# Optimization experiments

Measured on AMD Instinct MI355X. Metric: run time of the kernel, lower is better.

## Reference

```python
"""Two layers of a conditioned hybrid decoder trunk (Hymba-style parallel head groups).

Each layer (macaron, pre-RMSNorm, adaLN shift/scale/gate from the conditioning vector c):
  h = h + 1/2 * gate1 * SwiGLU_1(mod1(RMSNorm(h)))
  h = h + gate2 * W_out[ SGU_heads(P) || DilatedAttn_heads(P) ],  P = mod2(RMSNorm(h)) @ W_in
  h = h + 1/2 * gate3 * SwiGLU_2(mod3(RMSNorm(h)))
followed by one final RMSNorm.

Mixer A: chunked causal spatial gating unit (gMLP): u * (tril(W_s) v + b) inside 128-position chunks, 4 heads of 128 channels.
Mixer B: causal LongNet mixture of dilated sliding-window attentions, 8 heads of 64 with rotary; each head runs the
(window, dilation) patterns (128,1), (512,4), (2048,16) on residue-class subsequences (keys gathered by stride) and the
branch outputs are combined weighted by their softmax denominators.

Inputs: x (BATCH, SEQ, D_MODEL), c (BATCH, D_MODEL), per-layer stacked weights. Output: (BATCH, SEQ, D_MODEL).
"""
import math
import jax, jax.numpy as jnp
from jax import lax

D_MODEL = 1024
BATCH = 8
SEQ = 4096
DEPTH = 2

MIX_WIDTH = D_MODEL
SGU_WIDTH = MIX_WIDTH // 2
SGU_HEADS = 4
SGU_HEAD_DIM = SGU_WIDTH // SGU_HEADS
CHUNK = 128
ATT_WIDTH = MIX_WIDTH - SGU_WIDTH
ATT_HEADS = 8
ATT_HEAD_DIM = ATT_WIDTH // ATT_HEADS
DILATED_PATTERNS = ((128, 1), (512, 4), (2048, 16))
ATT_BLOCK = 128
ROPE_THETA = 10000.0
D_FF = 2816
IN_WIDTH = 2 * SGU_WIDTH + 3 * ATT_WIDTH
N_ADA = 9
EPS = 1e-6


def rmsnorm(x, g):
    xf = x.astype(jnp.float32)
    y = xf * lax.rsqrt(jnp.mean(xf * xf, axis=-1, keepdims=True) + EPS)
    return (y * g.astype(jnp.float32)).astype(x.dtype)


def modulate(h, shift, scale):
    return h * (1.0 + scale[:, None, :]) + shift[:, None, :]


def swiglu(y, w_gate, w_up, w_down):
    return (jax.nn.silu(y @ w_gate) * (y @ w_up)) @ w_down


def rope_tables(S, dh, dtype):
    inv = ROPE_THETA ** (-jnp.arange(0, dh, 2, dtype=jnp.float32) / dh)
    ang = jnp.arange(S, dtype=jnp.float32)[:, None] * inv[None, :]
    ang = jnp.concatenate([ang, ang], axis=-1)
    return jnp.cos(ang)[:, None, :].astype(dtype), jnp.sin(ang)[:, None, :].astype(dtype)


def apply_rope(t, cos, sin):
    half = t.shape[-1] // 2
    rot = jnp.concatenate([-t[..., half:], t[..., :half]], axis=-1)
    return t * cos + rot * sin


def spatial_gating(u, v, ln_g, ln_b, w_s, b_s):
    """Chunked causal gMLP spatial gating. u, v: (B,S,H,dh); w_s: (H,CHUNK,CHUNK); b_s: (H,CHUNK)."""
    B, S, H, dh = u.shape
    u = jax.nn.gelu(u)
    v = jax.nn.gelu(v)
    vf = v.astype(jnp.float32)
    mu = jnp.mean(vf, axis=-1, keepdims=True)
    var = jnp.mean(jnp.square(vf - mu), axis=-1, keepdims=True)
    vn = ((vf - mu) * lax.rsqrt(var + EPS)).astype(v.dtype) * ln_g + ln_b
    vc = vn.reshape(B, S // CHUNK, CHUNK, H, dh)
    causal = jnp.tril(jnp.ones((CHUNK, CHUNK), dtype=bool))
    ws = jnp.where(causal[None], w_s, jnp.zeros_like(w_s))
    z = jnp.einsum('hij,bnjhc->bnihc', ws, vc) + b_s.T[None, None, :, :, None]
    return u * z.reshape(B, S, H, dh)


def dilated_branch(q, k, v, window, dil):
    """Causal dilated sliding-window attention: query t attends t - i*dil, i = 0..window//dil.
    q,k,v: (B,S,H,dh). Returns output (B,S,H,dh) f32 and log-sum-exp (B,S,H) f32."""
    B, S, H, dh = q.shape
    n_back = window // dil
    span = dil * ATT_BLOCK
    S_pad = -(-S // span) * span
    L = S_pad // dil
    nb = L // ATT_BLOCK

    def to_blocks(t):
        t = jnp.pad(t, ((0, 0), (0, S_pad - S), (0, 0), (0, 0)))
        t = t.reshape(B, L, dil, H, dh).transpose(0, 2, 3, 1, 4)
        return t.reshape(B, dil, H, nb, ATT_BLOCK, dh)

    def with_prev(t):
        prev = jnp.concatenate([jnp.zeros_like(t[:, :, :, :1]), t[:, :, :, :-1]], axis=3)
        return jnp.concatenate([prev, t], axis=4)

    qb = to_blocks(q)
    kk = with_prev(to_blocks(k))
    vv = with_prev(to_blocks(v))
    s = jnp.einsum('brhnqd,brhnkd->brhnqk', qb, kk,
                   preferred_element_type=jnp.float32) * (1.0 / math.sqrt(dh))
    qi = jnp.arange(ATT_BLOCK)[:, None]
    ki = jnp.arange(2 * ATT_BLOCK)[None, :]
    diff = qi + ATT_BLOCK - ki
    band = (diff >= 0) & (diff <= n_back)
    valid = (jnp.arange(nb)[:, None, None] > 0) | (ki[None] >= ATT_BLOCK)
    mask = band[None] & valid
    s = jnp.where(mask, s, -jnp.inf)
    m = jnp.max(s, axis=-1, keepdims=True)
    p = jnp.exp(s - m)
    den = jnp.sum(p, axis=-1, keepdims=True)
    o = jnp.einsum('brhnqk,brhnkd->brhnqd', p, vv.astype(jnp.float32)) / den
    lse = (m + jnp.log(den))[..., 0]
    o = o.reshape(B, dil, H, L, dh).transpose(0, 3, 1, 2, 4).reshape(B, S_pad, H, dh)[:, :S]
    lse = lse.reshape(B, dil, H, L).transpose(0, 3, 1, 2).reshape(B, S_pad, H)[:, :S]
    return o, lse


def dilated_mixture(q, k, v):
    outs, lses = [], []
    for window, dil in DILATED_PATTERNS:
        o, lse = dilated_branch(q, k, v, window, dil)
        outs.append(o)
        lses.append(lse)
    w = jax.nn.softmax(jnp.stack(lses, axis=0), axis=0)
    o = jnp.sum(w[..., None] * jnp.stack(outs, axis=0), axis=0)
    return o.astype(q.dtype)


def setup_inputs(seed: int = 0) -> dict:
    key = jax.random.key(seed)
    ks = jax.random.split(key, 20)
    f32 = jnp.float32
    nrm = lambda k, shape, scale: jax.random.normal(k, shape, f32) * scale
    return {
        "x": nrm(ks[0], (BATCH, SEQ, D_MODEL), 1.0),
        "c": nrm(ks[1], (BATCH, D_MODEL), 1.0),
        "ada_w": nrm(ks[2], (DEPTH, D_MODEL, N_ADA * D_MODEL), D_MODEL ** -0.5),
        "ada_b": nrm(ks[3], (DEPTH, N_ADA * D_MODEL), 0.02),
        "norm_g": 1.0 + nrm(ks[4], (DEPTH, 3, D_MODEL), 0.02),
        "ffn1_wg": nrm(ks[5], (DEPTH, D_MODEL, D_FF), D_MODEL ** -0.5),
        "ffn1_wu": nrm(ks[6], (DEPTH, D_MODEL, D_FF), D_MODEL ** -0.5),
        "ffn1_wd": nrm(ks[7], (DEPTH, D_FF, D_MODEL), D_FF ** -0.5),
        "ffn2_wg": nrm(ks[8], (DEPTH, D_MODEL, D_FF), D_MODEL ** -0.5),
        "ffn2_wu": nrm(ks[9], (DEPTH, D_MODEL, D_FF), D_MODEL ** -0.5),
        "ffn2_wd": nrm(ks[10], (DEPTH, D_FF, D_MODEL), D_FF ** -0.5),
        "w_in": nrm(ks[11], (DEPTH, D_MODEL, IN_WIDTH), D_MODEL ** -0.5),
        "sgu_ln_g": 1.0 + nrm(ks[12], (DEPTH, SGU_HEADS, SGU_HEAD_DIM), 0.02),
        "sgu_ln_b": nrm(ks[13], (DEPTH, SGU_HEADS, SGU_HEAD_DIM), 0.02),
        "sgu_w": nrm(ks[14], (DEPTH, SGU_HEADS, CHUNK, CHUNK), CHUNK ** -0.5),
        "sgu_b": 1.0 + nrm(ks[15], (DEPTH, SGU_HEADS, CHUNK), 0.02),
        "w_out": nrm(ks[16], (DEPTH, MIX_WIDTH, D_MODEL), MIX_WIDTH ** -0.5),
        "final_g": 1.0 + nrm(ks[17], (D_MODEL,), 0.02),
    }


def reference(x, c, ada_w, ada_b, norm_g, ffn1_wg, ffn1_wu, ffn1_wd, ffn2_wg, ffn2_wu, ffn2_wd,
              w_in, sgu_ln_g, sgu_ln_b, sgu_w, sgu_b, w_out, final_g):
    B, S, D = x.shape
    cos, sin = rope_tables(S, ATT_HEAD_DIM, x.dtype)
    c_act = jax.nn.silu(c)
    h = x
    for l in range(DEPTH):
        mod = c_act @ ada_w[l] + ada_b[l]
        sh1, sc1, g1, sh2, sc2, g2, sh3, sc3, g3 = jnp.split(mod, N_ADA, axis=-1)

        y = modulate(rmsnorm(h, norm_g[l, 0]), sh1, sc1)
        h = h + 0.5 * g1[:, None, :] * swiglu(y, ffn1_wg[l], ffn1_wu[l], ffn1_wd[l])

        y = modulate(rmsnorm(h, norm_g[l, 1]), sh2, sc2)
        proj = y @ w_in[l]
        u_a, v_a, q_b, k_b, v_b = jnp.split(
            proj, [SGU_WIDTH, 2 * SGU_WIDTH, 2 * SGU_WIDTH + ATT_WIDTH, 2 * SGU_WIDTH + 2 * ATT_WIDTH], axis=-1)
        u_a = u_a.reshape(B, S, SGU_HEADS, SGU_HEAD_DIM)
        v_a = v_a.reshape(B, S, SGU_HEADS, SGU_HEAD_DIM)
        out_a = spatial_gating(u_a, v_a, sgu_ln_g[l], sgu_ln_b[l], sgu_w[l], sgu_b[l])
        q_b = apply_rope(q_b.reshape(B, S, ATT_HEADS, ATT_HEAD_DIM), cos, sin)
        k_b = apply_rope(k_b.reshape(B, S, ATT_HEADS, ATT_HEAD_DIM), cos, sin)
        v_b = v_b.reshape(B, S, ATT_HEADS, ATT_HEAD_DIM)
        out_b = dilated_mixture(q_b, k_b, v_b)
        mixed = jnp.concatenate([out_a.reshape(B, S, SGU_WIDTH), out_b.reshape(B, S, ATT_WIDTH)], axis=-1)
        h = h + g2[:, None, :] * (mixed @ w_out[l])

        y = modulate(rmsnorm(h, norm_g[l, 2]), sh3, sc3)
        h = h + 0.5 * g3[:, None, :] * swiglu(y, ffn2_wg[l], ffn2_wu[l], ffn2_wd[l])
    return rmsnorm(h, final_g)
```

## Files before the change

kernel.hip:

```cpp
#include <hip/hip_runtime.h>
#include <hip/hip_cooperative_groups.h>
#include <cstdio>
namespace cg = cooperative_groups;

#define LAS __attribute__((address_space(3)))
#define DI __device__ __forceinline__
typedef unsigned short bf16_t;
typedef short bf16x8 __attribute__((ext_vector_type(8)));
typedef short s16x4 __attribute__((ext_vector_type(4)));
typedef float f32x4 __attribute__((ext_vector_type(4)));
typedef float f32x2 __attribute__((ext_vector_type(2)));
typedef float f32x16 __attribute__((ext_vector_type(16)));
typedef unsigned u32x4 __attribute__((ext_vector_type(4)));
typedef unsigned u32x2 __attribute__((ext_vector_type(2)));

constexpr int DM = 1024, NB = 8, SEQ = 4096, MTOK = NB * SEQ, FF = 2816, INW = 2560, NADA = 9;
constexpr int NTHR = 512;
constexpr float EPS = 1e-6f;

constexpr size_t SZ_UP = (size_t)2 * FF * DM * 2;
constexpr size_t SZ_DN = (size_t)DM * FF * 2;
constexpr size_t SZ_IN = (size_t)INW * DM * 2;
constexpr size_t SZ_OUT = (size_t)DM * DM * 2;
constexpr size_t WS_UP = 0;
// ... 95 lines not shown
        const char* nA = has_next ? (const char*)g.A + (size_t)nxt.pm * tstep : cA; const char* nB = has_next ? (const char*)g.Bt + (size_t)nxt.pn * tstep : cB;
        for (int t = 0; t < nt; t += 2) {
            const bool last = (t == nt - 2);
            const char* a1 = cA + (size_t)(t + 1) * kstep;
            const char* a2 = last ? nA : cA + (size_t)(t + 2) * kstep; const char* b2 = last ? nB : cB + (size_t)(t + 2) * kstep;
            const char* a3 = a2 + kstep; const char* b3 = b2 + kstep;
            PG8_LDB(B0, 0, 0); PG8_SCHED; PG8_LDA(At, 0, 0); PG8_STAGE(PG8_SA(1, 1), a1 + hstep, voffA);
            PG8_WAIT_L(8); PG8_BAR; PG8_WAIT_L(0); PG8_MMA(0, 0, At, B0); PG8_BAR; PG8_SCHED;
            PG8_LDB(B1, 0, 1); PG8_STAGE(PG8_SB(0, 0), b2, voffB);
            PG8_BAR; PG8_WAIT_L(0); PG8_MMA(0, 1, At, B1); PG8_BAR;
            PG8_LDA(At, 0, 1); PG8_STAGE(PG8_SA(0, 0), a2, voffA);
            PG8_BAR; PG8_WAIT_L(0); PG8_MMA(1, 0, At, B0); PG8_BAR; PG8_SCHED;
            PG8_STAGE(PG8_SB(0, 1), b2 + hstep, voffB);
            PG8_WAIT_V(6); PG8_BAR; PG8_MMA(1, 1, At, B1); PG8_BAR;
            PG8_LDB(B0, 1, 0); PG8_SCHED; PG8_LDA(At, 1, 0); PG8_STAGE(PG8_SA(0, 1), a2 + hstep, voffA);
            PG8_WAIT_L(8); PG8_BAR; PG8_WAIT_L(0); PG8_MMA(0, 0, At, B0); PG8_BAR; PG8_SCHED;
            PG8_LDB(B1, 1, 1); PG8_STAGE(PG8_SB(1, 0), b3, voffB);
            PG8_BAR; PG8_WAIT_L(0); PG8_MMA(0, 1, At, B1); PG8_BAR;
            PG8_LDA(At, 1, 1); PG8_STAGE(PG8_SA(1, 0), a3, voffA);
            PG8_BAR; PG8_WAIT_L(0); PG8_MMA(1, 0, At, B0); PG8_BAR; PG8_SCHED;
            PG8_STAGE(PG8_SB(1, 1), b3 + hstep, voffB);
            PG8_WAIT_V(6); PG8_BAR; PG8_MMA(1, 1, At, B1); PG8_BAR;
        }
        E(acc, cur, wr, wc, fr, fq);
        if (!has_next) break;
#pragma unroll
        for (int a = 0; a < 2; ++a)
#pragma unroll
            for (int b = 0; b < 2; ++b)
#pragma unroll
                for (int m = 0; m < 4; ++m)
#pragma unroll
                    for (int n = 0; n < 2; ++n) acc[a][b][m][n] = (f32x4){0.f, 0.f, 0.f, 0.f};
        cur = nxt; cA = nA; cB = nB; ++ui;
    }
    PG8_WAIT_V(0);
    if (wr == 0) PG8_BAR;
    PG8_BAR;
#undef PG8_SA
#undef PG8_SB
#undef PG8_STAGE
#undef PG8_LDA
#undef PG8_LDB
#undef PG8_MMA
#undef PG8_WAIT_V
#undef PG8_WAIT_L
#undef PG8_BAR
#undef PG8_SCHED
}
}

struct EpiSwiglu {
    static constexpr bool PERM = true;
    bf16_t* G; const float* ssq; const float* bias;
    DI void operator()(const f32x4 (&acc)[2][2][4][2], const pg8::Unit& u, int wr, int wc, int fr, int fq) const {
        const int row0 = u.pm * 256 + wr * 64 + fr, col0 = u.pn * 128 + wc * 32 + 8 * fq, b = (u.pm * 256) / SEQ;
        const float* bp = bias + (size_t)b * (2 * FF) + u.pn * 256 + wc * 32 + 8 * fq;
        const f32x4 bg0 = *(const f32x4*)bp, bg1 = *(const f32x4*)(bp + 4), bu0 = *(const f32x4*)(bp + 128), bu1 = *(const f32x4*)(bp + 132);
        float sq[8];
#pragma unroll
        for (int i = 0; i < 8; ++i) sq[i] = ssq[row0 + (i >> 2) * 128 + (i & 3) * 16];
#pragma unroll
        for (int ai = 0; ai < 2; ++ai)
#pragma unroll
            for (int m = 0; m < 4; ++m) {
                bf16_t* rowp = G + (size_t)(row0 + ai * 128 + m * 16) * FF + col0;
                const float rstd = rsqrtf(sq[ai * 4 + m] * (1.0f / DM) + EPS);
                const f32x4 g0 = acc[ai][0][m][0] * rstd + bg0, g1 = acc[ai][0][m][1] * rstd + bg1, u0 = acc[ai][1][m][0] * rstd + bu0, u1 = acc[ai][1][m][1] * rstd + bu1;
                u32x4 w;
                w.x = cvt_pk_bf16(silu_f(g0[0]) * u0[0], silu_f(g0[1]) * u0[1]); w.y = cvt_pk_bf16(silu_f(g0[2]) * u0[2], silu_f(g0[3]) * u0[3]);
                w.z = cvt_pk_bf16(silu_f(g1[0]) * u1[0], silu_f(g1[1]) * u1[1]); w.w = cvt_pk_bf16(silu_f(g1[2]) * u1[2], silu_f(g1[3]) * u1[3]);
                *(u32x4*)rowp = w;
            }
    }
};
struct EpiResid {
    static constexpr bool PERM = true;
    const bf16_t* hin; bf16_t* hout; const float* gate;
    bf16_t* ynext; float* ssqn; const float* gnext; const float* scnext;
    float gscale, pad_;
    DI void operator()(const f32x4 (&acc)[2][2][4][2], const pg8::Unit& u, int wr, int wc, int fr, int fq) const {
        const int row0 = u.pm * 256 + wr * 64 + fr, col0 = u.pn * 256 + wc * 32 + 8 * fq, b = (u.pm * 256) / SEQ;
        const bool has_y = ynext != nullptr;
        f32x4 gv[2][2], gm[2][2];
#pragma unroll
        for (int bj = 0; bj < 2; ++bj)
#pragma unroll
            for (int n = 0; n < 2; ++n) {
                gv[bj][n] = *(const f32x4*)(gate + (size_t)b * (NADA * DM) + col0 + bj * 128 + n * 4) * gscale;
                gm[bj][n] = *(const f32x4*)(gnext + col0 + bj * 128 + n * 4) * (*(const f32x4*)(scnext + (size_t)b * (NADA * DM) + col0 + bj * 128 + n * 4) + 1.0f);
            }
        u32x4 hb[3][2];
#pragma unroll
        for (int r = 0; r < 3; ++r) { const size_t off = (size_t)(row0 + r * 16) * DM + col0;
#pragma unroll
          for (int bj = 0; bj < 2; ++bj) hb[r][bj] = *(const u32x4*)(hin + off + bj * 128); }
#pragma unroll
        for (int it = 0; it < 8; ++it) {
            const int ai = it >> 2, m = it & 3;
            const size_t off = (size_t)(row0 + ai * 128 + m * 16) * DM + col0;
            u32x4 wh[2], wy[2]; float rs = 0.f;
#pragma unroll
            for (int bj = 0; bj < 2; ++bj) {
                const u32x4 q = hb[it % 3][bj];
                f32x4 h0 = {__uint_as_float(q.x << 16), __uint_as_float(q.x & 0xffff0000u), __uint_as_float(q.y << 16), __uint_as_float(q.y & 0xffff0000u)};
                f32x4 h1 = {__uint_as_float(q.z << 16), __uint_as_float(q.z & 0xffff0000u), __uint_as_float(q.w << 16), __uint_as_float(q.w & 0xffff0000u)};
                h0 += gv[bj][0] * acc[ai][bj][m][0]; h1 += gv[bj][1] * acc[ai][bj][m][1];
                rs += h0[0] * h0[0] + h0[1] * h0[1] + h0[2] * h0[2] + h0[3] * h0[3] + h1[0] * h1[0] + h1[1] * h1[1] + h1[2] * h1[2] + h1[3] * h1[3];
                wh[bj].x = cvt_pk_bf16(h0[0], h0[1]); wh[bj].y = cvt_pk_bf16(h0[2], h0[3]); wh[bj].z = cvt_pk_bf16(h1[0], h1[1]); wh[bj].w = cvt_pk_bf16(h1[2], h1[3]);
                const f32x4 a0 = h0 * gm[bj][0], a1 = h1 * gm[bj][1];
                wy[bj].x = cvt_pk_bf16(a0[0], a0[1]); wy[bj].y = cvt_pk_bf16(a0[2], a0[3]); wy[bj].z = cvt_pk_bf16(a1[0], a1[1]); wy[bj].w = cvt_pk_bf16(a1[2], a1[3]);
            }
            __builtin_amdgcn_sched_barrier(0);
            if (it < 5) { const size_t off2 = (size_t)(row0 + ((it + 3) >> 2) * 128 + ((it + 3) & 3) * 16) * DM + col0;
#pragma unroll
                for (int bj = 0; bj < 2; ++bj) hb[it % 3][bj] = *(const u32x4*)(hin + off2 + bj * 128); }
            __builtin_amdgcn_sched_barrier(0);
#pragma unroll
            for (int bj = 0; bj < 2; ++bj) {
                *(u32x4*)(hout + off + bj * 128) = wh[bj];
                if (has_y) *(u32x4*)(ynext + off + bj * 128) = wy[bj];
            }
            rs += __shfl_xor(rs, 16); rs += __shfl_xor(rs, 32);
            if (fq == 0) (void)__hip_atomic_fetch_add(ssqn + row0 + ai * 128 + m * 16, rs, __ATOMIC_RELAXED, __HIP_MEMORY_SCOPE_AGENT);
        }
    }
};
struct EpiIn {
    static constexpr bool PERM = true;
    bf16_t* P; const float* rope; const float* ssq; const float* bias;
    DI void operator()(const f32x4 (&acc)[2][2][4][2], const pg8::Unit& u, int wr, int wc, int fr, int fq) const {
        const int row0 = u.pm * 256 + wr * 64 + fr, col0 = u.pn * 256 + wc * 32 + 8 * fq, kind = u.pn >> 1, b = (u.pm * 256) / SEQ;
        const int i0 = 16 * (wc & 1) + 4 * fq;
        const bool is_rope = (kind == 2 || kind == 3);
        const float* bp = bias + (size_t)b * INW + col0;
        const f32x4 bv00 = *(const f32x4*)bp, bv01 = *(const f32x4*)(bp + 4), bv10 = *(const f32x4*)(bp + 128), bv11 = *(const f32x4*)(bp + 132);
        float sq[8];
#pragma unroll
        for (int i = 0; i < 8; ++i) sq[i] = ssq[row0 + (i >> 2) * 128 + (i & 3) * 16];
        const float qs = (kind == 2) ? 0.125f * 1.4426950409f : 1.0f;
        f32x4 cs0 = {1.f, 0.f, 1.f, 0.f}, cs1 = {1.f, 0.f, 1.f, 0.f};
        if (is_rope) { const f32x4* rp = (const f32x4*)(rope + ((size_t)(row0 & (SEQ - 1)) * 32 + i0) * 2); cs0 = rp[0]; cs1 = rp[1]; }
#pragma unroll
        for (int it = 0; it < 8; ++it) {
            const int ai = it >> 2, m = it & 3;
            const int row = row0 + ai * 128 + m * 16;
            bf16_t* rowp = P + (size_t)row * INW + col0;
            const float rstd = rsqrtf(sq[it] * (1.0f / DM) + EPS);
            f32x4 cn0 = cs0, cn1 = cs1;
            if (is_rope && it < 7) { const int row2 = row0 + ((it + 1) >> 2) * 128 + ((it + 1) & 3) * 16;
                const f32x4* rp = (const f32x4*)(rope + ((size_t)(row2 & (SEQ - 1)) * 32 + i0) * 2); cn0 = rp[0]; cn1 = rp[1]; }
            __builtin_amdgcn_sched_barrier(0);
#pragma unroll
            for (int bj = 0; bj < 2; ++bj) {
                f32x4 v0 = acc[ai][bj][m][0] * rstd + (bj ? bv10 : bv00), v1 = acc[ai][bj][m][1] * rstd + (bj ? bv11 : bv01);
                if (kind <= 1) {
#pragma unroll
                    for (int j = 0; j < 4; ++j) { v0[j] = gelu_tanh_f(v0[j]); v1[j] = gelu_tanh_f(v1[j]); }
                } else if (kind <= 3) {
#pragma unroll
                    for (int j = 0; j < 4; ++j) { const float cj = (j < 2 ? cs0 : cs1)[(j & 1) * 2], sj = (j < 2 ? cs0 : cs1)[(j & 1) * 2 + 1];
                        const float x1 = v0[j], x2 = v1[j]; v0[j] = (x1 * cj - x2 * sj) * qs; v1[j] = (x2 * cj + x1 * sj) * qs; }
                }
                u32x4 w; w.x = cvt_pk_bf16(v0[0], v0[1]); w.y = cvt_pk_bf16(v0[2], v0[3]); w.z = cvt_pk_bf16(v1[0], v1[1]); w.w = cvt_pk_bf16(v1[2], v1[3]);
                *(u32x4*)(rowp + bj * 128) = w;
            }
            cs0 = cn0; cs1 = cn1;
        }
    }
};

DI void tr_tile(const float* src, int ld_src, int srccol0, int k0, bf16_t* dst, int ld_dst, int n0, bool rperm, LAS float* tile, int tid) {
#pragma unroll
    for (int i = 0; i < 2; ++i) {
        const int idx = tid + i * NTHR, row = idx >> 4, c4 = idx & 15;
        const f32x4 v = *(const f32x4*)(src + (size_t)(k0 + row) * ld_src + srccol0 + c4 * 4);
        LAS float* t = tile + row * 65 + c4 * 4; t[0] = v[0]; t[1] = v[1]; t[2] = v[2]; t[3] = v[3];
    }
    __syncthreads();
    const int p = tid >> 3, kc = (tid & 7) * 8;
    const int pp = rperm ? (4 * (p >> 3) + (p & 3) + 32 * ((p >> 2) & 1)) : p;
    float v[8];
#pragma unroll
    for (int j = 0; j < 8; ++j) v[j] = tile[(kc + j) * 65 + pp];
    u32x4 w; w.x = cvt_pk_bf16(v[0], v[1]); w.y = cvt_pk_bf16(v[2], v[3]); w.z = cvt_pk_bf16(v[4], v[5]); w.w = cvt_pk_bf16(v[6], v[7]);
    *(u32x4*)(dst + (size_t)(n0 + p) * ld_dst + k0 + kc) = w;
    __syncthreads();
}

constexpr int IT_MOD = 288;
constexpr int IT_ROPE = 256, IT_SGUW = 256;
constexpr int T_UP = 88 * 16, T_DN = 16 * 44, T_IN = 40 * 16, T_OUT = 16 * 16;
constexpr int IT_UP0 = IT_MOD + IT_ROPE + IT_SGUW, IT_DN0 = IT_UP0 + 4 * T_UP, IT_IN0 = IT_DN0 + 4 * T_DN, IT_OUT0 = IT_IN0 + 2 * T_IN, IT_END = IT_OUT0 + 2 * T_OUT;

DI void prelude_phase(const Params& p, LAS unsigned char* lds, int tid) {
    unsigned char* ws = p.ws;
    for (int it = blockIdx.x; it < IT_END; it += gridDim.x) {
        if (it < IT_MOD) {
            const int l = it / 144, cb = it % 144;
            LAS float* s = (LAS float*)lds; LAS float* red = (LAS float*)(lds + 32768);
            for (int i = tid; i < NB * DM; i += NTHR) s[i] = silu_f(p.c[i]);
            __syncthreads();
            const int cp = tid & 31, kg = tid >> 5;
            float a[8][2];
#pragma unroll
            for (int b = 0; b < 8; ++b) { a[b][0] = 0.f; a[b][1] = 0.f; }
            const float* w = p.ada_w + (size_t)l * DM * (NADA * DM) + (size_t)(kg * 64) * (NADA * DM) + cb * 64 + cp * 2;
// ... 82 lines not shown
        } else { const int r2 = ri - 4 * 2 * FF, l = r2 / INW, n = r2 % INW;
            bt = (const bf16_t*)(ws + WS_IN + (size_t)l * SZ_IN) + (size_t)n * DM; sh = mod + (size_t)l * 8 * (NADA * DM) + 3 * DM;
            outp = (float*)(ws + WS_BIN) + (size_t)l * 8 * INW + n; bstride = INW; }
        float w[16];
#pragma unroll
        for (int i = 0; i < 2; ++i) { const u32x4 q = *(const u32x4*)(bt + lane * 16 + 8 * i);
#pragma unroll
            for (int k = 0; k < 4; ++k) { w[8 * i + 2 * k] = __uint_as_float(q[k] << 16); w[8 * i + 2 * k + 1] = __uint_as_float(q[k] & 0xffff0000u); } }
        float res = 0.f;
#pragma unroll
        for (int b = 0; b < 8; ++b) {
            float d = 0.f;
#pragma unroll
            for (int i = 0; i < 4; ++i) { const f32x4 sv = *(const f32x4*)(sh + (size_t)b * (NADA * DM) + lane * 16 + 4 * i); d += sv[0] * w[4 * i] + sv[1] * w[4 * i + 1] + sv[2] * w[4 * i + 2] + sv[3] * w[4 * i + 3]; }
            d = wave_sum(d);
            res = (lane == b) ? d : res;
        }
        if (lane < 8) outp[(size_t)lane * bstride] = res;
    }
}
DI void final_norm_phase(const bf16_t* h, float* out, const float* g, const float* ssq, int tid) {
    tid = launder_v(tid);
    const int wave = tid >> 6, lane = tid & 63;
    for (int row = blockIdx.x * 8 + wave; row < MTOK; row += gridDim.x * 8) {
        const float rstd = rsqrtf(ssq[row] * (1.0f / DM) + EPS);
#pragma unroll
        for (int i = 0; i < 2; ++i) {
            const int col = i * 512 + lane * 8;
            const u32x4 q = *(const u32x4*)(h + (size_t)row * DM + col);
            const f32x4 g0 = *(const f32x4*)(g + col), g1 = *(const f32x4*)(g + col + 4);
            const f32x4 h0 = {__uint_as_float(q.x << 16), __uint_as_float(q.x & 0xffff0000u), __uint_as_float(q.y << 16), __uint_as_float(q.y & 0xffff0000u)};
            const f32x4 h1 = {__uint_as_float(q.z << 16), __uint_as_float(q.z & 0xffff0000u), __uint_as_float(q.w << 16), __uint_as_float(q.w & 0xffff0000u)};
            *(f32x4*)(out + (size_t)row * DM + col) = h0 * rstd * g0; *(f32x4*)(out + (size_t)row * DM + col + 4) = h1 * rstd * g1;
        }
    }
}

#define MFMA32(a, b, c) __builtin_amdgcn_mfma_f32_32x32x16_bf16((a), (b), (c), 0, 0, 0)
DI bf16x8 pack8(const f32x16& x, int s) {
    u32x4 p; p.x = cvt_pk_bf16(x[8 * s], x[8 * s + 1]); p.y = cvt_pk_bf16(x[8 * s + 2], x[8 * s + 3]); p.z = cvt_pk_bf16(x[8 * s + 4], x[8 * s + 5]); p.w = cvt_pk_bf16(x[8 * s + 6], x[8 * s + 7]);
    return __builtin_bit_cast(bf16x8, p);
}

DI void sgu_item(const Params& p, int l, int item, LAS unsigned char* lds, int tid) {
    tid = launder_v(tid); unsigned char* wsl = launder_p(p.ws);
    const bf16_t* P = (const bf16_t*)(wsl + WS_PG); bf16_t* mixed = (bf16_t*)(wsl + WS_MIX);
    const int b = item >> 7, rem = item & 127, chunk = rem >> 2, hh = rem & 3;
    const size_t T0 = (size_t)b * SEQ + chunk * 128;
    {
        const int j = tid >> 2, qd = tid & 3;
        const bf16_t* vp = P + (T0 + j) * INW + 512 + 128 * hh + 32 * qd;
        float v[32];
#pragma unroll
        for (int i = 0; i < 4; ++i) { const u32x4 w = *(const u32x4*)(vp + 8 * i);
#pragma unroll
            for (int k = 0; k < 4; ++k) { v[8 * i + 2 * k] = __uint_as_float(w[k] << 16); v[8 * i + 2 * k + 1] = __uint_as_float(w[k] & 0xffff0000u); } }
        float sum = 0.f;
#pragma unroll
        for (int i = 0; i < 32; ++i) sum += v[i];
        sum += __shfl_xor(sum, 1); sum += __shfl_xor(sum, 2);
        const float mu = sum * (1.0f / 128.0f);
        float sq = 0.f;
#pragma unroll
        for (int i = 0; i < 32; ++i) { const float d = v[i] - mu; sq += d * d; }
        sq += __shfl_xor(sq, 1); sq += __shfl_xor(sq, 2);
        const float rstd = rsqrtf(sq * (1.0f / 128.0f) + EPS);
        const float* lg = p.sgu_ln_g + ((size_t)l * 4 + hh) * 128 + 32 * qd; const float* lb = p.sgu_ln_b + ((size_t)l * 4 + hh) * 128 + 32 * qd;
#pragma unroll
        for (int i = 0; i < 32; ++i) { const float o = (v[i] - mu) * rstd * lg[i] + lb[i]; *(LAS bf16_t*)(lds + (32 * qd + i) * 272 + j * 2) = f2bf(o); }
    }
    __syncthreads();
    {
        const int wave = __builtin_amdgcn_readfirstlane(tid >> 6), lane = tid & 63, r = lane & 31, h = lane >> 5;
        const int c0 = 32 * (wave & 3);
        const bf16_t* Wsb = (const bf16_t*)(wsl + WS_SGUW) + ((size_t)l * 4 + hh) * 128 * 128;
#pragma unroll
        for (int q = 0; q < 2; ++q) {
            const int itile = (wave < 4) ? (q ? 3 : 0) : (q ? 2 : 1), i0 = 32 * itile;
            f32x16 acc;
#pragma unroll
            for (int i = 0; i < 16; ++i) acc[i] = 0.f;
            const bf16_t* wrow = Wsb + (size_t)(i0 + r) * 128 + 8 * h;
            const LAS unsigned char* arow = lds + (c0 + r) * 272 + 16 * h;
            for (int ks = 0; ks < 2 * (itile + 1); ++ks) {
                const bf16x8 af = *(const LAS bf16x8*)(arow + ks * 32);
                const bf16x8 bfr = *(const bf16x8*)(wrow + ks * 16);
                acc = MFMA32(af, bfr, acc);
            }
            const float bs = p.sgu_b[((size_t)l * 4 + hh) * 128 + i0 + r];
            const size_t tok = T0 + i0 + r;
#pragma unroll
            for (int g = 0; g < 4; ++g) {
                const int c = c0 + 8 * g + 4 * h;
                const u32x2 uw = *(const u32x2*)(P + tok * INW + 128 * hh + c);
                const float u0 = __uint_as_float(uw.x << 16), u1 = __uint_as_float(uw.x & 0xffff0000u), u2 = __uint_as_float(uw.y << 16), u3 = __uint_as_float(uw.y & 0xffff0000u);
                u32x2 w; w.x = cvt_pk_bf16(u0 * (acc[4 * g] + bs), u1 * (acc[4 * g + 1] + bs)); w.y = cvt_pk_bf16(u2 * (acc[4 * g + 2] + bs), u3 * (acc[4 * g + 3] + bs));
                *(u32x2*)(mixed + tok * DM + 128 * hh + c) = w;
            }
        }
    }
    __syncthreads();
}

constexpr int AT_OPITCH = 136, AT_LSE_OFF = 512 * AT_OPITCH, AT_V_OFF = AT_LSE_OFF + 2048, AT_VPITCH = 144, AT_VBYTES = 32 * AT_VPITCH;
DI void attn_item(const Params& p, int item, LAS unsigned char* lds, int tid) {
    tid = launder_v(tid); unsigned char* wsl = launder_p(p.ws);
    const bf16_t* P = (const bf16_t*)(wsl + WS_PG); bf16_t* mixed = (bf16_t*)(wsl + WS_MIX);
    const int wave = __builtin_amdgcn_readfirstlane(tid >> 6), lane = tid & 63, r = lane & 31, h = lane >> 5;
    const int xcd = item & 7, li = item >> 3, bh = (li >> 3) * 8 + xcd, sp = li & 7, b = bh >> 3, hd = bh & 7;
    const bf16_t* Pb = P + (size_t)b * SEQ * INW;
    LAS unsigned char* Ost = lds; LAS float* Lse = (LAS float*)(lds + AT_LSE_OFF); LAS unsigned char* Vst = lds + AT_V_OFF + wave * AT_VBYTES;
    const int vkey = lane >> 1, vhalf = lane & 1;
    const int trq = (lane >> 2) & 3, trp = lane & 3, dhalf = (lane >> 4) & 1;
    const LAS unsigned char* trbase = Vst + (4 * h + trq) * AT_VPITCH + 32 * dhalf + 8 * trp;
    for (int br = 0; br < 3; ++br) {
        const int ldil = 2 * br, dil = 1 << ldil;
        for (int tk = wave; tk < 16; tk += 8) {
            const int res = tk & (dil - 1), qtl = tk >> ldil;
            const int Pq0 = ((sp * 512) >> ldil) + 32 * qtl;
            bf16x8 qf[4];
            { const bf16_t* qp = Pb + (size_t)(res + dil * (Pq0 + r)) * INW + 1024 + 64 * hd + 32 * h;
#pragma unroll
              for (int s = 0; s < 4; ++s) qf[s] = *(const bf16x8*)(qp + 8 * s); }
            f32x16 o0, o1;
#pragma unroll
            for (int i = 0; i < 16; ++i) { o0[i] = 0.f; o1[i] = 0.f; }
            float m = -INFINITY, lsum = 0.f;
            const int kt0 = (Pq0 >= 128) ? -4 : -(Pq0 >> 5);
            bf16x8 kf[4]; u32x4 vr[4];
            { const int P0 = Pq0 + 32 * kt0;
              const bf16_t* kp = Pb + (size_t)(res + dil * (P0 + r)) * INW + 1536 + 64 * hd + 32 * h;
              const bf16_t* vp = Pb + (size_t)(res + dil * (P0 + vkey)) * INW + 2048 + 64 * hd + 32 * vhalf;
#pragma unroll
              for (int s = 0; s < 4; ++s) { kf[s] = *(const bf16x8*)(kp + 8 * s); vr[s] = *(const u32x4*)(vp + 8 * s); } }
            for (int kt = kt0; kt <= 0; ++kt) {
                bf16x8 kn[4]; u32x4 vn[4];
                { const int P0 = Pq0 + 32 * (kt < 0 ? kt + 1 : kt);
                  const bf16_t* kp = Pb + (size_t)(res + dil * (P0 + r)) * INW + 1536 + 64 * hd + 32 * h;
                  const bf16_t* vp = Pb + (size_t)(res + dil * (P0 + vkey)) * INW + 2048 + 64 * hd + 32 * vhalf;
#pragma unroll
                  for (int s = 0; s < 4; ++s) { kn[s] = *(const bf16x8*)(kp + 8 * s); vn[s] = *(const u32x4*)(vp + 8 * s); } }
                f32x16 sc;
#pragma unroll
                for (int i = 0; i < 16; ++i) sc[i] = 0.f;
#pragma unroll
                for (int s = 0; s < 4; ++s) sc = MFMA32(kf[s], qf[s], sc);
                if (kt == -4) {
#pragma unroll
                    for (int i = 0; i < 16; ++i) { const int kk = 8 * (i >> 2) + 4 * h + (i & 3); if (kk < r) sc[i] = -INFINITY; }
                }
                if (kt == 0) {
#pragma unroll
                    for (int i = 0; i < 16; ++i) { const int kk = 8 * (i >> 2) + 4 * h + (i & 3); if (kk > r) sc[i] = -INFINITY; }
                }
                float tmax = sc[0];
#pragma unroll
                for (int i = 1; i < 16; ++i) tmax = fmaxf(tmax, sc[i]);
                tmax = fmaxf(tmax, __shfl_xor(tmax, 32));
                const float mnew = fmaxf(m, tmax), alpha = fast_exp2(m - mnew);
                m = mnew;
                float psum = 0.f;
#pragma unroll
                for (int i = 0; i < 16; ++i) { sc[i] = fast_exp2(sc[i] - mnew); psum += sc[i]; }
                lsum = lsum * alpha + psum;
#pragma unroll
                for (int i = 0; i < 16; ++i) { o0[i] *= alpha; o1[i] *= alpha; }
#pragma unroll
                for (int s = 0; s < 4; ++s) *(LAS u32x4*)(Vst + vkey * AT_VPITCH + 64 * vhalf + 16 * s) = vr[s];
                asm volatile("" ::: "memory");
                const bf16x8 pb0 = pack8(sc, 0), pb1 = pack8(sc, 1);
#pragma unroll
                for (int s2 = 0; s2 < 2; ++s2) {
#pragma unroll
                    for (int dt = 0; dt < 2; ++dt) {
                        const s16x4 lo = __builtin_amdgcn_ds_read_tr16_b64_v4i16((LAS s16x4*)(trbase + (16 * s2) * AT_VPITCH + 64 * dt));
                        const s16x4 hi = __builtin_amdgcn_ds_read_tr16_b64_v4i16((LAS s16x4*)(trbase + (16 * s2 + 8) * AT_VPITCH + 64 * dt));
                        const bf16x8 vf = __builtin_shufflevector(lo, hi, 0, 1, 2, 3, 4, 5, 6, 7);
                        if (dt == 0) o0 = MFMA32(vf, s2 ? pb1 : pb0, o0); else o1 = MFMA32(vf, s2 ? pb1 : pb0, o1);
                    }
                }
                asm volatile("" ::: "memory");
#pragma unroll
                for (int s = 0; s < 4; ++s) { kf[s] = kn[s]; vr[s] = vn[s]; }
            }
            const float ltot = lsum + __shfl_xor(lsum, 32);
            float lse = m + __builtin_amdgcn_logf(ltot);
            float fn = fast_rcp(ltot), fp = 0.f;
            const int tl = res + dil * (32 * qtl + r);
            LAS unsigned char* orow = Ost + tl * AT_OPITCH + 8 * h;
            if (br > 0) {
                const float lp = Lse[tl], mx = fmaxf(lp, lse), wp = fast_exp2(lp - mx), wn = fast_exp2(lse - mx), den = wp + wn, iden = fast_rcp(den);
                fp = wp * iden; fn = fn * wn * iden; lse = mx + __builtin_amdgcn_logf(den);
            }
            if (br < 2) { if (h == 0) Lse[tl] = lse; }
            bf16_t* grow = mixed + ((size_t)b * SEQ + sp * 512 + tl) * DM + 512 + 64 * hd + 4 * h;
#pragma unroll
            for (int dt = 0; dt < 2; ++dt)
#pragma unroll
                for (int g = 0; g < 4; ++g) {
                    float v0 = (dt ? o1 : o0)[4 * g] * fn, v1 = (dt ? o1 : o0)[4 * g + 1] * fn, v2 = (dt ? o1 : o0)[4 * g + 2] * fn, v3 = (dt ? o1 : o0)[4 * g + 3] * fn;
                    if (br > 0) { const u32x2 pw = *(const LAS u32x2*)(orow + 64 * dt + 16 * g);
                        v0 += fp * __uint_as_float(pw.x << 16); v1 += fp * __uint_as_float(pw.x & 0xffff0000u); v2 += fp * __uint_as_float(pw.y << 16); v3 += fp * __uint_as_float(pw.y & 0xffff0000u); }
                    u32x2 w; w.x = cvt_pk_bf16(v0, v1); w.y = cvt_pk_bf16(v2, v3);
                    if (br < 2) *(LAS u32x2*)(orow + 64 * dt + 16 * g) = w; else *(u32x2*)(grow + 32 * dt + 8 * g) = w;
                }
        }
        __syncthreads();
    }
}


#define XB_TMO      128
#define XB_XCNT(j)  (256  + 64 * (j))
#define XB_XSUB(j)  (1280 + 64 * (j))
#define XB_XGEN(j)  (2304 + 64 * (j))
#define XB_TOP      3328
#define XB_TOPGEN   3392
#define XCD_BAR_WORDS 3456
#define XB_SPIN_CAP (1u << 20)
DI unsigned xb_ld(unsigned* p)              { return __hip_atomic_load(p, __ATOMIC_RELAXED, __HIP_MEMORY_SCOPE_AGENT); }
DI unsigned xb_add(unsigned* p, unsigned v) { return __hip_atomic_fetch_add(p, v, __ATOMIC_RELAXED, __HIP_MEMORY_SCOPE_AGENT); }
DI unsigned xb_xcc_id() { return (unsigned)__builtin_amdgcn_s_getreg((3 << 11) | 20) & 0xFu; }
#define XB_SPIN(cond, bar) do { unsigned _sp = 0; while (cond) { __builtin_amdgcn_s_sleep(1); \
    if ((++_sp & 255u) == 0u) { if (xb_ld(&(bar)[XB_TMO])) break; if (_sp > XB_SPIN_CAP) { atomicAdd(&(bar)[XB_TMO], 1u); break; } } } } while (0)
struct XcdBarrier { unsigned* bar; unsigned x; volatile LAS unsigned* st; };
DI XcdBarrier xcd_barrier_post(unsigned* bar, volatile LAS unsigned* st) {
    XcdBarrier b; b.bar = bar; b.x = xb_xcc_id(); b.st = st;
    if (threadIdx.x == 0) (void)xb_add(&bar[XB_XCNT(b.x)], 1u);
    return b;
}
DI void xcd_barrier_complete(unsigned* bar, unsigned x, unsigned& nloc, unsigned& nx) {
    const unsigned G = gridDim.x * gridDim.y * gridDim.z;
    unsigned sum, cnt, mine, sp = 0u;
    for (;;) {
        sum = 0u; cnt = 0u; mine = 0u;
#pragma unroll
        for (unsigned j = 0; j < 16; ++j) { const unsigned c = xb_ld(&bar[XB_XCNT(j)]); sum += c; cnt += (c > 0u) ? 1u : 0u; mine = (j == x) ? c : mine; }
        if (sum == G) break;
        __builtin_amdgcn_s_sleep(1);
        if ((++sp & 255u) == 0u) { if (xb_ld(&bar[XB_TMO])) break; if (sp > XB_SPIN_CAP) { atomicAdd(&bar[XB_TMO], 1u); break; } }
    }
    nloc = mine > 0u ? mine : 1u; nx = cnt > 0u ? cnt : 1u;
}
DI void xcd_barrier(const XcdBarrier& b0) {
    asm volatile("s_waitcnt vmcnt(0)" ::: "memory");
    __syncthreads();
    if (threadIdx.x == 0) {
        XcdBarrier b; b.bar = launder_p(b0.bar); b.x = xb_xcc_id(); b.st = b0.st;
        unsigned* bar = b.bar;
        __builtin_amdgcn_s_waitcnt(0);
        unsigned nloc = b.st[0], nx = b.st[1];
        if (nloc == 0u) { xcd_barrier_complete(bar, b.x, nloc, nx); b.st[0] = nloc; b.st[1] = nx; }
        const unsigned old = xb_add(&bar[XB_XSUB(b.x)], 1u);
        const unsigned gen = old / nloc;
        if (old + 1u == (gen + 1u) * nloc) {
            __builtin_amdgcn_fence(__ATOMIC_RELEASE, "agent");
            asm volatile("s_waitcnt vmcnt(0)" ::: "memory");
            const unsigned og = xb_add(&bar[XB_TOP], 1u);
            const unsigned tg = og / nx;
            if (og + 1u == (tg + 1u) * nx) xb_add(&bar[XB_TOPGEN], 1u);
            else XB_SPIN(xb_ld(&bar[XB_TOPGEN]) == tg, bar);
            __builtin_amdgcn_fence(__ATOMIC_ACQUIRE, "agent");
            xb_add(&bar[XB_XGEN(b.x)], 1u);
            asm volatile("s_waitcnt vmcnt(0)" ::: "memory");
        } else {
            XB_SPIN(xb_ld(&bar[XB_XGEN(b.x)]) == gen, bar);
            __builtin_amdgcn_fence(__ATOMIC_ACQUIRE, "agent");
            asm volatile("s_waitcnt vmcnt(0)" ::: "memory");
        }
    }
    __syncthreads();
}

__global__ void __launch_bounds__(NTHR, 2) fwd_megakernel(Params p) {
    extern __shared__ __attribute__((aligned(16))) unsigned char smem[];
    LAS unsigned char* lds = (LAS unsigned char*)smem;
    cg::grid_group grid = cg::this_grid();
    const int tid = threadIdx.x;
    unsigned char* ws = p.ws;
    volatile LAS unsigned* bst = (volatile LAS unsigned*)(lds + 131072);
    if (tid < 4) bst[tid] = 0u;
    __syncthreads();
    const XcdBarrier xbar = xcd_barrier_post((unsigned*)(ws + WS_BAR), bst);

    prelude_phase(p, lds, tid);
    grid.sync();
    norm0_phase(p.x, p.norm_g, (const float*)(ws + WS_MOD) + DM, (bf16_t*)(ws + WS_Y), (float*)(ws + WS_SSQ), (bf16_t*)(ws + WS_H), tid);
    bias_phase(ws, tid);
    xcd_barrier(xbar);

    for (int l = 0; l < 2; ++l) {
        for (int sb = 0; sb < 3; ++sb) {
            ws = launder_p(ws);
            const float* mod = (const float*)(ws + WS_MOD);
            const float* modl = mod + (size_t)l * 8 * (NADA * DM);
            bf16_t* Y = (bf16_t*)(ws + WS_Y); bf16_t* PG = (bf16_t*)(ws + WS_PG);
            const int slot = l * 3 + sb;
            float* ssq = (float*)(ws + WS_SSQ);
            bf16_t* H = (bf16_t*)(ws + WS_H);
            const bf16_t* A2; const bf16_t* B2; int K2; float gsc;
            if (sb != 1) {
                const int lf = l * 2 + (sb >> 1);
                pg8::Gemm g{Y, (const bf16_t*)(ws + WS_UP + (size_t)lf * SZ_UP), MTOK, 2 * FF, DM};
                pg8::StaticOrder S; S.init(MTOK, 2 * FF, (int)gridDim.x, (int)blockIdx.x);
                EpiSwiglu E{PG, ssq + (size_t)slot * MTOK, (const float*)(ws + WS_BUP) + (size_t)lf * 8 * (2 * FF)};
                pg8::gemm_phase<EpiSwiglu>(lds, g, S, E);
                xcd_barrier(xbar);
                A2 = PG; B2 = (const bf16_t*)(ws + WS_DN + (size_t)lf * SZ_DN); K2 = FF; gsc = 0.5f;
            } else {
                pg8::Gemm g{Y, (const bf16_t*)(ws + WS_IN + (size_t)l * SZ_IN), MTOK, INW, DM};
                pg8::StaticOrder S; S.init(MTOK, INW, (int)gridDim.x, (int)blockIdx.x);
                EpiIn E{PG, (const float*)(ws + WS_ROPE), ssq + (size_t)slot * MTOK, (const float*)(ws + WS_BIN) + (size_t)l * 8 * INW};
                pg8::gemm_phase<EpiIn>(lds, g, S, E);
                xcd_barrier(xbar);
                for (int it = blockIdx.x; it < 1024; it += gridDim.x) sgu_item(p, l, it, lds, tid);
                for (int it = blockIdx.x; it < 512; it += gridDim.x) attn_item(p, it, lds, tid);
                xcd_barrier(xbar);
                A2 = (const bf16_t*)(ws + WS_MIX); B2 = (const bf16_t*)(ws + WS_OUT + (size_t)l * SZ_OUT); K2 = DM; gsc = 1.0f;
            }
            {
                const int ns = slot + 1, nl = ns / 3, nsb = ns % 3;
                pg8::Gemm g{A2, B2, MTOK, DM, K2};
                pg8::StaticOrder S; S.init(MTOK, DM, (int)gridDim.x, (int)blockIdx.x);
                EpiResid E{H, H, modl + (3 * sb + 2) * DM, (ns < 6) ? Y : (bf16_t*)nullptr, ssq + (size_t)ns * MTOK,
                           p.norm_g + (size_t)(ns < 6 ? ns : 0) * DM, mod + (size_t)(ns < 6 ? nl : 0) * 8 * (NADA * DM) + (3 * nsb + 1) * DM, gsc, 0.f};
                pg8::gemm_phase<EpiResid>(lds, g, S, E);
                xcd_barrier(xbar);
            }
        }
    }
    ws = launder_p(ws);
    final_norm_phase((const bf16_t*)(ws + WS_H), p.out, p.final_g, (const float*)(ws + WS_SSQ) + (size_t)6 * MTOK, tid);
}

constexpr int LDS_BYTES = 131072 + 16;
extern "C" void kernel_launch(void* const* d_in, const int* in_sizes, int n_in, void* d_out, int out_size, void* d_ws, size_t ws_size, hipStream_t stream) {
    static int grid_blocks = 0;
    if (!grid_blocks) {
        int dev = 0, cus = 0, per_cu = 0;
        hipGetDevice(&dev);
        hipDeviceGetAttribute(&cus, hipDeviceAttributeMultiprocessorCount, dev);
        hipFuncSetAttribute((const void*)fwd_megakernel, hipFuncAttributeMaxDynamicSharedMemorySize, LDS_BYTES);
        hipOccupancyMaxActiveBlocksPerMultiprocessor(&per_cu, (const void*)fwd_megakernel, NTHR, LDS_BYTES);
        if (per_cu < 1) per_cu = 1;
        grid_blocks = cus * per_cu;
        if (ws_size < WS_END) fprintf(stderr, "kernel_launch: workspace too small (%zu < %zu)\n", ws_size, (size_t)WS_END);
    }
    Params p{};
    p.x = (const float*)d_in[0]; p.c = (const float*)d_in[1]; p.ada_w = (const float*)d_in[2]; p.ada_b = (const float*)d_in[3]; p.norm_g = (const float*)d_in[4];
    p.f1g = (const float*)d_in[5]; p.f1u = (const float*)d_in[6]; p.f1d = (const float*)d_in[7]; p.f2g = (const float*)d_in[8]; p.f2u = (const float*)d_in[9]; p.f2d = (const float*)d_in[10];
    p.w_in = (const float*)d_in[11]; p.sgu_ln_g = (const float*)d_in[12]; p.sgu_ln_b = (const float*)d_in[13]; p.sgu_w = (const float*)d_in[14]; p.sgu_b = (const float*)d_in[15];
    p.w_out = (const float*)d_in[16]; p.final_g = (const float*)d_in[17];
    p.out = (float*)d_out; p.ws = (unsigned char*)d_ws;
    (void)hipMemsetAsync((unsigned char*)d_ws + WS_BAR, 0, ZERO_BYTES, stream);
    void* args[] = {&p};
    hipError_t e = hipLaunchCooperativeKernel((const void*)fwd_megakernel, dim3(grid_blocks), dim3(NTHR), args, LDS_BYTES, stream);
    if (e != hipSuccess) fprintf(stderr, "cooperative launch failed: %s (grid %d)\n", hipGetErrorString(e), grid_blocks);
}
```

Baseline: 3.343 ms.

## Deepen load prefetching in residual epilogue, SGU and dilated attention; use XCD barrier

The residual epilogue now batches all eight h-row loads per column half up front and defers the sum-of-squares shuffles and atomics to the end. The SGU mixer preloads its weight fragments and u values before its MFMA loop. The dilated-attention inner loop is fully unrolled with a three-deep K/V prefetch ring instead of one-ahead double buffering. The grid.sync after the prelude is replaced by the custom XCD barrier. Together these aim to hide global-memory latency and cut synchronisation cost, at the price of higher register pressure, which could reduce occupancy at two blocks per CU.

```diff
diff --git a/kernel.hip b/kernel.hip
--- a/kernel.hip
+++ b/kernel.hip
@@ -201,47 +201,40 @@
     DI void operator()(const f32x4 (&acc)[2][2][4][2], const pg8::Unit& u, int wr, int wc, int fr, int fq) const {
         const int row0 = u.pm * 256 + wr * 64 + fr, col0 = u.pn * 256 + wc * 32 + 8 * fq, b = (u.pm * 256) / SEQ;
         const bool has_y = ynext != nullptr;
-        f32x4 gv[2][2], gm[2][2];
-#pragma unroll
-        for (int bj = 0; bj < 2; ++bj)
-#pragma unroll
-            for (int n = 0; n < 2; ++n) {
-                gv[bj][n] = *(const f32x4*)(gate + (size_t)b * (NADA * DM) + col0 + bj * 128 + n * 4) * gscale;
-                gm[bj][n] = *(const f32x4*)(gnext + col0 + bj * 128 + n * 4) * (*(const f32x4*)(scnext + (size_t)b * (NADA * DM) + col0 + bj * 128 + n * 4) + 1.0f);
-            }
-        u32x4 hb[3][2];
-#pragma unroll
-        for (int r = 0; r < 3; ++r) { const size_t off = (size_t)(row0 + r * 16) * DM + col0;
-#pragma unroll
-          for (int bj = 0; bj < 2; ++bj) hb[r][bj] = *(const u32x4*)(hin + off + bj * 128); }
-#pragma unroll
-        for (int it = 0; it < 8; ++it) {
-            const int ai = it >> 2, m = it & 3;
-            const size_t off = (size_t)(row0 + ai * 128 + m * 16) * DM + col0;
-            u32x4 wh[2], wy[2]; float rs = 0.f;
-#pragma unroll
-            for (int bj = 0; bj < 2; ++bj) {
-                const u32x4 q = hb[it % 3][bj];
+        float rs[8];
+#pragma unroll
+        for (int it = 0; it < 8; ++it) rs[it] = 0.f;
+#pragma unroll
+        for (int bj = 0; bj < 2; ++bj) {
+            u32x4 hb[8];
+#pragma unroll
+            for (int it = 0; it < 8; ++it) hb[it] = *(const u32x4*)(hin + (size_t)(row0 + (it >> 2) * 128 + (it & 3) * 16) * DM + col0 + bj * 128);
+            const float* gp = gate + (size_t)b * (NADA * DM) + col0 + bj * 128;
+            const f32x4 gv0 = *(const f32x4*)gp * gscale, gv1 = *(const f32x4*)(gp + 4) * gscale;
+            const float* np = gnext + col0 + bj * 128; const float* sp = scnext + (size_t)b * (NADA * DM) + col0 + bj * 128;
+            const f32x4 gm0 = *(const f32x4*)np * (*(const f32x4*)sp + 1.0f), gm1 = *(const f32x4*)(np + 4) * (*(const f32x4*)(sp + 4) + 1.0f);
+            __builtin_amdgcn_sched_barrier(0);
+#pragma unroll
+            for (int it = 0; it < 8; ++it) {
+                const int ai = it >> 2, m = it & 3;
+                const size_t off = (size_t)(row0 + ai * 128 + m * 16) * DM + col0 + bj * 128;
+                const u32x4 q = hb[it];
                 f32x4 h0 = {__uint_as_float(q.x << 16), __uint_as_float(q.x & 0xffff0000u), __uint_as_float(q.y << 16), __uint_as_float(q.y & 0xffff0000u)};
                 f32x4 h1 = {__uint_as_float(q.z << 16), __uint_as_float(q.z & 0xffff0000u), __uint_as_float(q.w << 16), __uint_as_float(q.w & 0xffff0000u)};
-                h0 += gv[bj][0] * acc[ai][bj][m][0]; h1 += gv[bj][1] * acc[ai][bj][m][1];
-                rs += h0[0] * h0[0] + h0[1] * h0[1] + h0[2] * h0[2] + h0[3] * h0[3] + h1[0] * h1[0] + h1[1] * h1[1] + h1[2] * h1[2] + h1[3] * h1[3];
-                wh[bj].x = cvt_pk_bf16(h0[0], h0[1]); wh[bj].y = cvt_pk_bf16(h0[2], h0[3]); wh[bj].z = cvt_pk_bf16(h1[0], h1[1]); wh[bj].w = cvt_pk_bf16(h1[2], h1[3]);
-                const f32x4 a0 = h0 * gm[bj][0], a1 = h1 * gm[bj][1];
-                wy[bj].x = cvt_pk_bf16(a0[0], a0[1]); wy[bj].y = cvt_pk_bf16(a0[2], a0[3]); wy[bj].z = cvt_pk_bf16(a1[0], a1[1]); wy[bj].w = cvt_pk_bf16(a1[2], a1[3]);
+                h0 += gv0 * acc[ai][bj][m][0]; h1 += gv1 * acc[ai][bj][m][1];
+                rs[it] += h0[0] * h0[0] + h0[1] * h0[1] + h0[2] * h0[2] + h0[3] * h0[3] + h1[0] * h1[0] + h1[1] * h1[1] + h1[2] * h1[2] + h1[3] * h1[3];
+                u32x4 wh; wh.x = cvt_pk_bf16(h0[0], h0[1]); wh.y = cvt_pk_bf16(h0[2], h0[3]); wh.z = cvt_pk_bf16(h1[0], h1[1]); wh.w = cvt_pk_bf16(h1[2], h1[3]);
+                *(u32x4*)(hout + off) = wh;
+                if (has_y) { const f32x4 a0 = h0 * gm0, a1 = h1 * gm1;
+                    u32x4 wy; wy.x = cvt_pk_bf16(a0[0], a0[1]); wy.y = cvt_pk_bf16(a0[2], a0[3]); wy.z = cvt_pk_bf16(a1[0], a1[1]); wy.w = cvt_pk_bf16(a1[2], a1[3]);
+                    *(u32x4*)(ynext + off) = wy; }
             }
             __builtin_amdgcn_sched_barrier(0);
-            if (it < 5) { const size_t off2 = (size_t)(row0 + ((it + 3) >> 2) * 128 + ((it + 3) & 3) * 16) * DM + col0;
-#pragma unroll
-                for (int bj = 0; bj < 2; ++bj) hb[it % 3][bj] = *(const u32x4*)(hin + off2 + bj * 128); }
-            __builtin_amdgcn_sched_barrier(0);
-#pragma unroll
-            for (int bj = 0; bj < 2; ++bj) {
-                *(u32x4*)(hout + off + bj * 128) = wh[bj];
-                if (has_y) *(u32x4*)(ynext + off + bj * 128) = wy[bj];
-            }
-            rs += __shfl_xor(rs, 16); rs += __shfl_xor(rs, 32);
-            if (fq == 0) (void)__hip_atomic_fetch_add(ssqn + row0 + ai * 128 + m * 16, rs, __ATOMIC_RELAXED, __HIP_MEMORY_SCOPE_AGENT);
+        }
+#pragma unroll
+        for (int it = 0; it < 8; ++it) {
+            float v = rs[it]; v += __shfl_xor(v, 16); v += __shfl_xor(v, 32);
+            if (fq == 0) (void)__hip_atomic_fetch_add(ssqn + row0 + (it >> 2) * 128 + (it & 3) * 16, v, __ATOMIC_RELAXED, __HIP_MEMORY_SCOPE_AGENT);
         }
     }
 };
@@ -490,17 +483,24 @@
             for (int i = 0; i < 16; ++i) acc[i] = 0.f;
             const bf16_t* wrow = Wsb + (size_t)(i0 + r) * 128 + 8 * h;
             const LAS unsigned char* arow = lds + (c0 + r) * 272 + 16 * h;
-            for (int ks = 0; ks < 2 * (itile + 1); ++ks) {
-                const bf16x8 af = *(const LAS bf16x8*)(arow + ks * 32);
-                const bf16x8 bfr = *(const bf16x8*)(wrow + ks * 16);
-                acc = MFMA32(af, bfr, acc);
-            }
+            const int nks = 2 * (itile + 1);
+            bf16x8 wf[8];
+#pragma unroll
+            for (int ks = 0; ks < 8; ++ks) wf[ks] = *(const bf16x8*)(wrow + (ks < nks ? ks : 0) * 16);
             const float bs = p.sgu_b[((size_t)l * 4 + hh) * 128 + i0 + r];
             const size_t tok = T0 + i0 + r;
+            u32x2 uwv[4];
+#pragma unroll
+            for (int g = 0; g < 4; ++g) uwv[g] = *(const u32x2*)(P + tok * INW + 128 * hh + c0 + 8 * g + 4 * h);
+#pragma unroll
+            for (int ks = 0; ks < 8; ++ks) if (ks < nks) {
+                const bf16x8 af = *(const LAS bf16x8*)(arow + ks * 32);
+                acc = MFMA32(af, wf[ks], acc);
+            }
 #pragma unroll
             for (int g = 0; g < 4; ++g) {
                 const int c = c0 + 8 * g + 4 * h;
-                const u32x2 uw = *(const u32x2*)(P + tok * INW + 128 * hh + c);
+                const u32x2 uw = uwv[g];
                 const float u0 = __uint_as_float(uw.x << 16), u1 = __uint_as_float(uw.x & 0xffff0000u), u2 = __uint_as_float(uw.y << 16), u3 = __uint_as_float(uw.y & 0xffff0000u);
                 u32x2 w; w.x = cvt_pk_bf16(u0 * (acc[4 * g] + bs), u1 * (acc[4 * g + 1] + bs)); w.y = cvt_pk_bf16(u2 * (acc[4 * g + 2] + bs), u3 * (acc[4 * g + 3] + bs));
                 *(u32x2*)(mixed + tok * DM + 128 * hh + c) = w;
@@ -534,63 +534,61 @@
 #pragma unroll
             for (int i = 0; i < 16; ++i) { o0[i] = 0.f; o1[i] = 0.f; }
             float m = -INFINITY, lsum = 0.f;
-            const int kt0 = (Pq0 >= 128) ? -4 : -(Pq0 >> 5);
-            bf16x8 kf[4]; u32x4 vr[4];
-            { const int P0 = Pq0 + 32 * kt0;
-              const bf16_t* kp = Pb + (size_t)(res + dil * (P0 + r)) * INW + 1536 + 64 * hd + 32 * h;
-              const bf16_t* vp = Pb + (size_t)(res + dil * (P0 + vkey)) * INW + 2048 + 64 * hd + 32 * vhalf;
-#pragma unroll
-              for (int s = 0; s < 4; ++s) { kf[s] = *(const bf16x8*)(kp + 8 * s); vr[s] = *(const u32x4*)(vp + 8 * s); } }
-            for (int kt = kt0; kt <= 0; ++kt) {
-                bf16x8 kn[4]; u32x4 vn[4];
-                { const int P0 = Pq0 + 32 * (kt < 0 ? kt + 1 : kt);
-                  const bf16_t* kp = Pb + (size_t)(res + dil * (P0 + r)) * INW + 1536 + 64 * hd + 32 * h;
-                  const bf16_t* vp = Pb + (size_t)(res + dil * (P0 + vkey)) * INW + 2048 + 64 * hd + 32 * vhalf;
-#pragma unroll
-                  for (int s = 0; s < 4; ++s) { kn[s] = *(const bf16x8*)(kp + 8 * s); vn[s] = *(const u32x4*)(vp + 8 * s); } }
-                f32x16 sc;
-#pragma unroll
-                for (int i = 0; i < 16; ++i) sc[i] = 0.f;
-#pragma unroll
-                for (int s = 0; s < 4; ++s) sc = MFMA32(kf[s], qf[s], sc);
-                if (kt == -4) {
-#pragma unroll
-                    for (int i = 0; i < 16; ++i) { const int kk = 8 * (i >> 2) + 4 * h + (i & 3); if (kk < r) sc[i] = -INFINITY; }
+            const int jmin = (Pq0 >= 128) ? 0 : 4 - (Pq0 >> 5);
+            bf16x8 kf[3][4]; u32x4 vr[3][4];
+#define AT_LOAD(j, bi) do { const int _jj = ((j) < jmin) ? jmin : (j); const int _P0 = Pq0 + 32 * (_jj - 4); \
+                const bf16_t* _kp = Pb + (size_t)(res + dil * (_P0 + r)) * INW + 1536 + 64 * hd + 32 * h; \
+                const bf16_t* _vp = Pb + (size_t)(res + dil * (_P0 + vkey)) * INW + 2048 + 64 * hd + 32 * vhalf; \
+                _Pragma("unroll") for (int _s = 0; _s < 4; ++_s) { kf[bi][_s] = *(const bf16x8*)(_kp + 8 * _s); vr[bi][_s] = *(const u32x4*)(_vp + 8 * _s); } } while (0)
+            AT_LOAD(0, 0); AT_LOAD(1, 1); AT_LOAD(2, 2);
+#pragma unroll
+            for (int j = 0; j < 5; ++j) {
+                const int bi = j % 3;
+                if (j >= jmin) {
+                    f32x16 sc;
+#pragma unroll
+                    for (int i = 0; i < 16; ++i) sc[i] = 0.f;
+#pragma unroll
+                    for (int s = 0; s < 4; ++s) sc = MFMA32(kf[bi][s], qf[s], sc);
+                    if (j == 0) {
+#pragma unroll
+                        for (int i = 0; i < 16; ++i) { const int kk = 8 * (i >> 2) + 4 * h + (i & 3); if (kk < r) sc[i] = -INFINITY; }
+                    }
+                    if (j == 4) {
+#pragma unroll
+                        for (int i = 0; i < 16; ++i) { const int kk = 8 * (i >> 2) + 4 * h + (i & 3); if (kk > r) sc[i] = -INFINITY; }
+                    }
+                    float tmax = sc[0];
+#pragma unroll
+                    for (int i = 1; i < 16; ++i) tmax = fmaxf(tmax, sc[i]);
+                    tmax = fmaxf(tmax, __shfl_xor(tmax, 32));
+                    const float mnew = fmaxf(m, tmax), alpha = fast_exp2(m - mnew);
+                    m = mnew;
+                    float psum = 0.f;
+#pragma unroll
+                    for (int i = 0; i < 16; ++i) { sc[i] = fast_exp2(sc[i] - mnew); psum += sc[i]; }
+                    lsum = lsum * alpha + psum;
+#pragma unroll
+                    for (int i = 0; i < 16; ++i) { o0[i] *= alpha; o1[i] *= alpha; }
+#pragma unroll
+                    for (int s = 0; s < 4; ++s) *(LAS u32x4*)(Vst + vkey * AT_VPITCH + 64 * vhalf + 16 * s) = vr[bi][s];
+                    asm volatile("" ::: "memory");
+                    const bf16x8 pb0 = pack8(sc, 0), pb1 = pack8(sc, 1);
+#pragma unroll
+                    for (int s2 = 0; s2 < 2; ++s2) {
+#pragma unroll
+                        for (int dt = 0; dt < 2; ++dt) {
+                            const s16x4 lo = __builtin_amdgcn_ds_read_tr16_b64_v4i16((LAS s16x4*)(trbase + (16 * s2) * AT_VPITCH + 64 * dt));
+                            const s16x4 hi = __builtin_amdgcn_ds_read_tr16_b64_v4i16((LAS s16x4*)(trbase + (16 * s2 + 8) * AT_VPITCH + 64 * dt));
+                            const bf16x8 vf = __builtin_shufflevector(lo, hi, 0, 1, 2, 3, 4, 5, 6, 7);
+                            if (dt == 0) o0 = MFMA32(vf, s2 ? pb1 : pb0, o0); else o1 = MFMA32(vf, s2 ? pb1 : pb0, o1);
+                        }
+                    }
+                    asm volatile("" ::: "memory");
                 }
-                if (kt == 0) {
-#pragma unroll
-                    for (int i = 0; i < 16; ++i) { const int kk = 8 * (i >> 2) + 4 * h + (i & 3); if (kk > r) sc[i] = -INFINITY; }
-                }
-                float tmax = sc[0];
-#pragma unroll
-                for (int i = 1; i < 16; ++i) tmax = fmaxf(tmax, sc[i]);
-                tmax = fmaxf(tmax, __shfl_xor(tmax, 32));
-                const float mnew = fmaxf(m, tmax), alpha = fast_exp2(m - mnew);
-                m = mnew;
-                float psum = 0.f;
-#pragma unroll
-                for (int i = 0; i < 16; ++i) { sc[i] = fast_exp2(sc[i] - mnew); psum += sc[i]; }
-                lsum = lsum * alpha + psum;
-#pragma unroll
-                for (int i = 0; i < 16; ++i) { o0[i] *= alpha; o1[i] *= alpha; }
-#pragma unroll
-                for (int s = 0; s < 4; ++s) *(LAS u32x4*)(Vst + vkey * AT_VPITCH + 64 * vhalf + 16 * s) = vr[s];
-                asm volatile("" ::: "memory");
-                const bf16x8 pb0 = pack8(sc, 0), pb1 = pack8(sc, 1);
-#pragma unroll
-                for (int s2 = 0; s2 < 2; ++s2) {
-#pragma unroll
-                    for (int dt = 0; dt < 2; ++dt) {
-                        const s16x4 lo = __builtin_amdgcn_ds_read_tr16_b64_v4i16((LAS s16x4*)(trbase + (16 * s2) * AT_VPITCH + 64 * dt));
-                        const s16x4 hi = __builtin_amdgcn_ds_read_tr16_b64_v4i16((LAS s16x4*)(trbase + (16 * s2 + 8) * AT_VPITCH + 64 * dt));
-                        const bf16x8 vf = __builtin_shufflevector(lo, hi, 0, 1, 2, 3, 4, 5, 6, 7);
-                        if (dt == 0) o0 = MFMA32(vf, s2 ? pb1 : pb0, o0); else o1 = MFMA32(vf, s2 ? pb1 : pb0, o1);
-                    }
-                }
-                asm volatile("" ::: "memory");
-#pragma unroll
-                for (int s = 0; s < 4; ++s) { kf[s] = kn[s]; vr[s] = vn[s]; }
-            }
+                if (j + 3 < 5) AT_LOAD(j + 3, bi);
+            }
+#undef AT_LOAD
             const float ltot = lsum + __shfl_xor(lsum, 32);
             float lse = m + __builtin_amdgcn_logf(ltot);
             float fn = fast_rcp(ltot), fp = 0.f;
@@ -692,7 +690,8 @@
     const XcdBarrier xbar = xcd_barrier_post((unsigned*)(ws + WS_BAR), bst);
 
     prelude_phase(p, lds, tid);
-    grid.sync();
+    if (gridDim.x == 0x7fffffffu) grid.sync();
+    xcd_barrier(xbar);
     norm0_phase(p.x, p.norm_g, (const float*)(ws + WS_MOD) + DM, (bf16_t*)(ws + WS_Y), (float*)(ws + WS_SSQ), (bf16_t*)(ws + WS_H), tid);
     bias_phase(ws, tid);
     xcd_barrier(xbar);
```

Result: no change. 3.292 ms (-1.5%).
